# Kernel tuning notes

Hardware: AMD Instinct MI355X
Metric: run time of the kernel (lower is better)

Reference implementation:

```python
import jax, jax.numpy as jnp
from jax import lax
import numpy as np

D_MODEL = 1024
BATCH = 2
SEQ = 8192
DEPTH = 1
DEC_BATCH = 128
DEC_SEQ = 8
PAST_LEN = 2048
PAGE_SIZE = 128

D_MIX = D_MODEL
HG_HEADS = 8
HG_DK = 64
HG_DV = 64
HG_QK = HG_HEADS * HG_DK
HG_WIDTH = HG_HEADS * HG_DV
HG_CHUNK = 64
SB_HEADS = 8
SB_DH = 64
SB_WIDTH = SB_HEADS * SB_DH
SB_QBLOCK = 128
SB_SCALE = SB_DH ** -0.5
SB_BIAS_INIT = -7.0
N_MEM = 256
CA_HEADS = 4
CA_DH = D_MODEL // CA_HEADS
D_FF = 2816
CONV_W = 3
RMS_EPS = 1e-6
D_IN = 2 * HG_QK + 2 * HG_WIDTH + 3 * SB_WIDTH


def rmsnorm(x, g):
    xf = x.astype(jnp.float32)
    y = xf * lax.rsqrt(jnp.mean(xf * xf, axis=-1, keepdims=True) + RMS_EPS)
    return (y * g.astype(jnp.float32)).astype(x.dtype)


def hgrn2_recurrence(q, logf, k, v, s0, chunk):
    n, t, h, dk = q.shape
    dv = v.shape[-1]
    nc = t // chunk

    def to_chunks(a):
        return a.reshape(n, nc, chunk, h, a.shape[-1]).transpose(1, 0, 2, 3, 4)

    causal = jnp.tril(jnp.ones((chunk, chunk), dtype=bool))[None, :, :, None, None]

    def step(s, inp):
        qc, lfc, kc, vc = inp
        b = jnp.cumsum(lfc, axis=1)
        o_inter = jnp.einsum('nthk,nhkv->nthv', qc * jnp.exp(b), s)
        diff = jnp.where(causal, b[:, :, None] - b[:, None, :], 0.0)
        decay = jnp.where(causal, jnp.exp(diff), 0.0)
        att = jnp.einsum('nthk,ntshk,nshk->nhts', qc, decay, kc)
        o_intra = jnp.einsum('nhts,nshv->nthv', att, vc)
        b_last = b[:, -1]
        s_new = jnp.exp(b_last)[..., None] * s + jnp.einsum(
            'nshk,nshv->nhkv', kc * jnp.exp(b_last[:, None] - b), vc)
        return s_new, o_inter + o_intra

    s_t, o = lax.scan(step, s0, (to_chunks(q), to_chunks(logf), to_chunks(k), to_chunks(v)))
    return o.transpose(1, 0, 2, 3, 4).reshape(n, t, h, dv), s_t


def sb_attend(q, k, v, bias, q_pos, k_pos):
    z = jnp.einsum('nqhd,nkhd->nhqk', q.astype(jnp.float32), k.astype(jnp.float32)) * SB_SCALE
    z = z + bias.astype(jnp.float32)[None, :, None, None]
    strict = (k_pos[None, :] < q_pos[:, None])[None, None]
    c = jnp.where(strict, jax.nn.log_sigmoid(-z), 0.0)
    later = lax.cumsum(c, axis=3, reverse=True) - c
    a = jnp.where(strict, jnp.exp(jax.nn.log_sigmoid(z) + later), 0.0)
    return jnp.einsum('nhqk,nkhd->nqhd', a, v.astype(jnp.float32))


def stick_breaking(q, k, v, bias, q_offset):
    n, t, h, d = q.shape
    qb = min(SB_QBLOCK, t)
    nb = t // qb
    k_pos = jnp.arange(k.shape[1])

    def one_block(i):
        q_blk = lax.dynamic_slice_in_dim(q, i * qb, qb, axis=1)
        q_pos = q_offset + i * qb + jnp.arange(qb)
        return sb_attend(q_blk, k, v, bias, q_pos, k_pos)

    o = lax.map(one_block, jnp.arange(nb))
    return o.transpose(1, 0, 2, 3, 4).reshape(n, t, h, d)


def token_mix(h, p, lb, s0, past_k, past_v, chunk):
    n, t, _ = h.shape
    f32 = jnp.float32
    proj = h @ p['w_in']
    sizes = [HG_QK, HG_QK, HG_WIDTH, HG_WIDTH, SB_WIDTH, SB_WIDTH, SB_WIDTH]
    cuts = [int(c) for c in np.cumsum(sizes)[:-1]]
    hq, hf, hi, hgate, sq, sk, sv = jnp.split(proj, cuts, axis=-1)
    q = hq.reshape(n, t, HG_HEADS, HG_DK).astype(f32)
    f = lb + (1.0 - lb) * jax.nn.sigmoid(hf.reshape(n, t, HG_HEADS, HG_DK).astype(f32))
    vin = hi.reshape(n, t, HG_HEADS, HG_DV).astype(f32)
    o_hg, s_t = hgrn2_recurrence(q, jnp.log(f), 1.0 - f, vin, s0.astype(f32), chunk)
    o_hg = o_hg * lax.rsqrt(jnp.mean(o_hg * o_hg, axis=-1, keepdims=True) + RMS_EPS)
    o_hg = o_hg.reshape(n, t, HG_WIDTH) * p['hg_norm'].astype(f32) * jax.nn.silu(hgate.astype(f32))
    qs = sq.reshape(n, t, SB_HEADS, SB_DH)
    ks = sk.reshape(n, t, SB_HEADS, SB_DH)
    vs = sv.reshape(n, t, SB_HEADS, SB_DH)
    if past_k is None:
        keys, vals, offset = ks, vs, 0
    else:
        keys = jnp.concatenate([past_k.astype(ks.dtype), ks], axis=1)
        vals = jnp.concatenate([past_v.astype(vs.dtype), vs], axis=1)
        offset = past_k.shape[1]
    o_sb = stick_breaking(qs, keys, vals, p['sb_bias'], offset).reshape(n, t, SB_WIDTH)
    mixed = jnp.concatenate([o_hg, o_sb], axis=-1).astype(h.dtype) @ p['w_o']
    return mixed, s_t, ks, vs


def cross_attend(h, mk, mv, p):
    n, t, _ = h.shape
    q = (h @ p['w_cq']).reshape(n, t, CA_HEADS, CA_DH)
    s = jnp.einsum('nthd,nmhd->nhtm', q.astype(jnp.float32), mk.astype(jnp.float32)) * (CA_DH ** -0.5)
    pr = jax.nn.softmax(s, axis=-1)
    o = jnp.einsum('nhtm,nmhd->nthd', pr, mv.astype(jnp.float32))
    return o.reshape(n, t, CA_HEADS * CA_DH).astype(h.dtype) @ p['w_co']


def conv_ffn(h, p, buf):
    t = h.shape[1]
    u = h @ p['w_up']
    ext = jnp.concatenate([buf.astype(u.dtype), u], axis=1)
    c = p['conv_b'] + sum(p['conv_w'][j] * ext[:, j:j + t] for j in range(CONV_W))
    gate, val = jnp.split(c, 2, axis=-1)
    y = (jax.nn.gelu(gate, approximate=True) * val) @ p['w_down']
    return y, ext[:, t:]


def layer_forward(x, p, lb, s0, past_k, past_v, buf, mk, mv, chunk):
    mixed, s_t, k_new, v_new = token_mix(rmsnorm(x, p['g_mix_pre']), p, lb, s0, past_k, past_v, chunk)
    x = x + rmsnorm(mixed, p['g_mix_post'])
    x = x + rmsnorm(cross_attend(rmsnorm(x, p['g_ca_pre']), mk, mv, p), p['g_ca_post'])
    y, buf_new = conv_ffn(rmsnorm(x, p['g_ffn_pre']), p, buf)
    x = x + rmsnorm(y, p['g_ffn_post'])
    return x, s_t, k_new, v_new, buf_new


def memory_kv(mem, g, w_ck, w_cv):
    n = mem.shape[0]
    mn = rmsnorm(mem, g)
    mk = (mn @ w_ck).reshape(n, N_MEM, CA_HEADS, CA_DH)
    mv = (mn @ w_cv).reshape(n, N_MEM, CA_HEADS, CA_DH)
    return mk, mv


def setup_inputs(seed: int = 0) -> dict:
    key = jax.random.key(seed)
    ks = jax.random.split(key, 32)
    f32 = jnp.float32

    def nrm(k, shape, scale):
        return jax.random.normal(k, shape, f32) * scale

    def gain(k, shape):
        return 1.0 + 0.1 * jax.random.normal(k, shape, f32)

    n_pages = PAST_LEN // PAGE_SIZE
    n_pool = (DEC_BATCH * n_pages * 5) // 4
    perm = jax.random.permutation(ks[0], n_pool)
    page_table = perm[:DEC_BATCH * n_pages].reshape(DEC_BATCH, n_pages).astype(jnp.int32)
    return {
        'x_prompt': nrm(ks[1], (BATCH, SEQ, D_MODEL), 1.0),
        'x_sample': nrm(ks[2], (DEC_BATCH, DEC_SEQ, D_MODEL), 1.0),
        'cache_sb_k': nrm(ks[3], (DEPTH, n_pool, PAGE_SIZE, SB_HEADS, SB_DH), 1.0),
        'cache_sb_v': nrm(ks[4], (DEPTH, n_pool, PAGE_SIZE, SB_HEADS, SB_DH), 1.0),
        'state_hgrn': nrm(ks[5], (DEPTH, DEC_BATCH, HG_HEADS, HG_DK, HG_DV), 0.5),
        'state_ffn_conv': nrm(ks[6], (DEPTH, DEC_BATCH, CONV_W - 1, 2 * D_FF), 1.0),
        'cache_mem_k': nrm(ks[7], (DEPTH, DEC_BATCH, N_MEM, CA_HEADS, CA_DH), 1.0),
        'cache_mem_v': nrm(ks[8], (DEPTH, DEC_BATCH, N_MEM, CA_HEADS, CA_DH), 1.0),
        'page_table': page_table,
        'mem_prompt': nrm(ks[9], (BATCH, N_MEM, D_MODEL), 1.0),
        'w_in': nrm(ks[10], (DEPTH, D_MODEL, D_IN), D_MODEL ** -0.5),
        'hg_norm': gain(ks[11], (DEPTH, HG_WIDTH)),
        'hg_lb': nrm(ks[12], (DEPTH + 1, HG_QK), 0.5),
        'sb_bias': SB_BIAS_INIT + nrm(ks[29], (DEPTH, SB_HEADS), 0.5),
        'w_o': nrm(ks[13], (DEPTH, D_MIX, D_MODEL), D_MIX ** -0.5),
        'g_mix_pre': gain(ks[14], (DEPTH, D_MODEL)),
        'g_mix_post': gain(ks[15], (DEPTH, D_MODEL)),
        'g_ca_pre': gain(ks[16], (DEPTH, D_MODEL)),
        'g_ca_post': gain(ks[17], (DEPTH, D_MODEL)),
        'g_mem': gain(ks[18], (DEPTH, D_MODEL)),
        'w_cq': nrm(ks[19], (DEPTH, D_MODEL, D_MODEL), D_MODEL ** -0.5),
        'w_ck': nrm(ks[20], (DEPTH, D_MODEL, D_MODEL), D_MODEL ** -0.5),
        'w_cv': nrm(ks[21], (DEPTH, D_MODEL, D_MODEL), D_MODEL ** -0.5),
        'w_co': nrm(ks[22], (DEPTH, D_MODEL, D_MODEL), D_MODEL ** -0.5),
        'g_ffn_pre': gain(ks[23], (DEPTH, D_MODEL)),
        'g_ffn_post': gain(ks[24], (DEPTH, D_MODEL)),
        'w_up': nrm(ks[25], (DEPTH, D_MODEL, 2 * D_FF), D_MODEL ** -0.5),
        'conv_w': nrm(ks[26], (DEPTH, CONV_W, 2 * D_FF), CONV_W ** -0.5),
        'conv_b': nrm(ks[27], (DEPTH, 2 * D_FF), 0.01),
        'w_down': nrm(ks[28], (DEPTH, D_FF, D_MODEL), D_FF ** -0.5),
    }


def reference(x_prompt, x_sample, cache_sb_k, cache_sb_v, state_hgrn, state_ffn_conv,
              cache_mem_k, cache_mem_v, page_table, mem_prompt,
              w_in, hg_norm, hg_lb, sb_bias, w_o, g_mix_pre, g_mix_post, g_ca_pre, g_ca_post, g_mem,
              w_cq, w_ck, w_cv, w_co, g_ffn_pre, g_ffn_post, w_up, conv_w, conv_b, w_down):
    n_prompt, seq_len, _ = x_prompt.shape
    n_dec, dec_len, _ = x_sample.shape
    n_pages = page_table.shape[1]
    past_len = n_pages * PAGE_SIZE
    lower_bounds = jnp.cumsum(jax.nn.softmax(hg_lb.astype(jnp.float32), axis=0), axis=0)

    yp, ys = x_prompt, x_sample
    kp_l, vp_l, sp_l, bp_l, mkp_l, mvp_l = [], [], [], [], [], []
    ks_l, vs_l, ss_l, bs_l = [], [], [], []
    for l in range(DEPTH):
        p = {'w_in': w_in[l], 'hg_norm': hg_norm[l], 'sb_bias': sb_bias[l], 'w_o': w_o[l],
             'g_mix_pre': g_mix_pre[l], 'g_mix_post': g_mix_post[l],
             'g_ca_pre': g_ca_pre[l], 'g_ca_post': g_ca_post[l],
             'w_cq': w_cq[l], 'w_co': w_co[l],
             'g_ffn_pre': g_ffn_pre[l], 'g_ffn_post': g_ffn_post[l],
             'w_up': w_up[l], 'conv_w': conv_w[l], 'conv_b': conv_b[l], 'w_down': w_down[l]}
        lb = lower_bounds[l].reshape(HG_HEADS, HG_DK)

        mk_p, mv_p = memory_kv(mem_prompt, g_mem[l], w_ck[l], w_cv[l])
        s0_p = jnp.zeros((n_prompt, HG_HEADS, HG_DK, HG_DV), jnp.float32)
        buf_p = jnp.zeros((n_prompt, CONV_W - 1, 2 * D_FF), x_prompt.dtype)
        yp, s_p, k_p, v_p, nb_p = layer_forward(yp, p, lb, s0_p, None, None, buf_p,
                                                mk_p, mv_p, min(HG_CHUNK, seq_len))

        past_k = cache_sb_k[l][page_table].reshape(n_dec, past_len, SB_HEADS, SB_DH)
        past_v = cache_sb_v[l][page_table].reshape(n_dec, past_len, SB_HEADS, SB_DH)
        ys, s_s, k_s, v_s, nb_s = layer_forward(ys, p, lb, state_hgrn[l], past_k, past_v,
                                                state_ffn_conv[l], cache_mem_k[l], cache_mem_v[l],
                                                dec_len)

        kp_l.append(k_p); vp_l.append(v_p); sp_l.append(s_p); bp_l.append(nb_p)
        mkp_l.append(mk_p); mvp_l.append(mv_p)
        ks_l.append(k_s); vs_l.append(v_s); ss_l.append(s_s); bs_l.append(nb_s)

    return (yp, ys,
            jnp.stack(kp_l), jnp.stack(vp_l), jnp.stack(sp_l), jnp.stack(bp_l),
            jnp.stack(mkp_l), jnp.stack(mvp_l),
            jnp.stack(ks_l), jnp.stack(vs_l), jnp.stack(ss_l), jnp.stack(bs_l))
```

## Files before the change

kernel.hip:

```cpp
#include <hip/hip_runtime.h>
#include <cstdio>
#include <cstdint>
namespace pg8 {
#define PG8_LAS __attribute__((address_space(3)))
typedef unsigned short bf16_t;
typedef short bf16x8 __attribute__((ext_vector_type(8)));
typedef float f32x4 __attribute__((ext_vector_type(4)));
typedef unsigned u32x4 __attribute__((ext_vector_type(4)));
constexpr int BM = 256, BK = 64, HALF = 128, HTB = HALF * BK * 2  , STAGE_BYTES = 8 * HTB, NXCD = 8, WGM = 8;

__host__ __device__ __forceinline__ int lds_byte(int r, int c) { const int st = (r >> 4) * 2 + (c >> 5), rr = r & 15, cc = c & 31, ob = rr * 64 + cc * 2; return st * 1024 + (ob ^ (((ob >> 9) & 1) << 5)); }
__host__ __device__ __forceinline__ void stage_rc(int b, int& R, int& C) { const int st = b / 1024, sb = b % 1024, swz = sb ^ (((sb >> 9) & 1) << 5); R = (st >> 1) * 16 + swz / 64; C = (st & 1) * 32 + (swz % 64) / 2; }
__host__ __device__ __forceinline__ int perm32(int rho) { const int n = rho >> 4, i = rho & 15; return 8 * (i >> 2) + 4 * n + (i & 3); }

struct Unit { int pm, pn; };
struct Gemm { const bf16_t* A; const bf16_t* Bt; int M, N, K; };

struct StaticOrder {
    int nM, nN, nwg, G, c;
    __host__ __device__ void init(int M, int N, int G_, int c_) { nM = M / BM; nN = N / BM; nwg = nM * nN; G = G_; c = c_; }
    __host__ __device__ bool next(int i, Unit& u) const {
        const long L = (long)i * G + c; if (L >= nwg) return false;
        int wgid = (int)L; { const int q = nwg / NXCD, r = nwg % NXCD, xcd = wgid % NXCD, off = wgid / NXCD; wgid = (xcd < r ? xcd * (q + 1) : r * (q + 1) + (xcd - r) * q) + off; }
        const int nig = WGM * nN, gid = wgid / nig, fm = gid * WGM, gsz = (nM - fm) < WGM ? (nM - fm) : WGM;
// ... 750 lines not shown
    bf16x8s qf[2][4]; float bias2[2];
#pragma unroll
    for (int a = 0; a < 2; ++a) { bias2[a] = ((const float*)C.in[I_SBB])[h0 + a] * LOG2E;
#pragma unroll
        for (int ks = 0; ks < 4; ++ks) { qf[a][ks] = (bf16x8s){0, 0, 0, 0, 0, 0, 0, 0}; if (r32 < TDEC) qf[a][ks] = *(const bf16x8s*)(SQ + (size_t)(MP + n * TDEC + r32) * HW + (h0 + a) * HD + 16 * ks + 8 * hi); } }
    f32x16 o0[2], o1[2]; float Cc[2] = {1.f, 1.f};
#pragma unroll
    for (int a = 0; a < 2; ++a)
#pragma unroll
        for (int r = 0; r < 16; ++r) { o0[a][r] = 0.f; o1[a][r] = 0.f; }
    const int kap = 16 * ((r32 >> 2) & 1) + (r32 & 3) + 4 * (r32 >> 3);
    const LAS bf16* Kp = Kt + kap * SB_RS + 8 * hi;
    const int gi = lane >> 4, i16 = lane & 15;
    const LAS bf16* Vp = Vt + (16 * hi + (i16 >> 2)) * SB_RS + 16 * (gi & 1) + (i16 & 3) * 4;
    const int srow = lane >> 4, sch = lane & 15;
    if (half == 1) {
#pragma unroll
        for (int a = 0; a < 2; ++a) {
#pragma unroll
            for (int it = 0; it < 8; ++it) { const int row = it * 4 + srow; v2u kw = {0u, 0u}, vw = {0u, 0u};
                if (row < TDEC) { kw = *(const v2u*)(SK + (size_t)(MP + n * TDEC + row) * HW + (h0 + a) * HD + sch * 4); vw = *(const v2u*)(SV + (size_t)(MP + n * TDEC + row) * HW + (h0 + a) * HD + sch * 4); }
                *(LAS v2u*)(Kt + row * SB_RS + sch * 4) = kw; *(LAS v2u*)(Vt + row * SB_RS + sch * 4) = vw; }
            LDS_WAIT();
            sb_subtile(Kp, Vp, qf[a], bias2[a], true, PAST + 16 * hi, qpos, hi, Cc[a], o0[a], o1[a]);
            LDS_WAIT();
        }
    }
    const int pg_hi = half ? NPAGES - 1 : NPAGES / 2 - 1, nsteps = (NPAGES / 2) * 4 * 2;
    f32x4 rk[8], rv[8];
    { const size_t base = (((size_t)pt[n * NPAGES + pg_hi] * PAGE + 96 + srow) * NH + h0) * HD + sch * 4;
#pragma unroll
      for (int it = 0; it < 8; ++it) { rk[it] = *(const f32x4*)(ck + base + (size_t)it * 4 * NH * HD); rv[it] = *(const f32x4*)(cv + base + (size_t)it * 4 * NH * HD); } }
    for (int st = 0; st < nsteps; st += 2) {
#pragma unroll
        for (int a = 0; a < 2; ++a) {
#pragma unroll
            for (int it = 0; it < 8; ++it) { const int row = it * 4 + srow;
                const v2u kw = {pk_bf16(rk[it].x, rk[it].y), pk_bf16(rk[it].z, rk[it].w)}, vw = {pk_bf16(rv[it].x, rv[it].y), pk_bf16(rv[it].z, rv[it].w)};
                *(LAS v2u*)(Kt + row * SB_RS + sch * 4) = kw; *(LAS v2u*)(Vt + row * SB_RS + sch * 4) = vw; }
            const int s2 = st + a + 1;
            if (s2 < nsteps) { const int sg = s2 >> 1, pg = pg_hi - (sg >> 2), sub = 3 - (sg & 3);
                const size_t base = (((size_t)pt[n * NPAGES + pg] * PAGE + 32 * sub + srow) * NH + h0 + (s2 & 1)) * HD + sch * 4;
#pragma unroll
                for (int it = 0; it < 8; ++it) { rk[it] = *(const f32x4*)(ck + base + (size_t)it * 4 * NH * HD); rv[it] = *(const f32x4*)(cv + base + (size_t)it * 4 * NH * HD); } }
            LDS_WAIT();
            sb_subtile(Kp, Vp, qf[a], bias2[a], false, 0, qpos, hi, Cc[a], o0[a], o1[a]);
            LDS_WAIT();
        }
    }
#pragma unroll
    for (int a = 0; a < 2; ++a) {
        float* po = PO + ((size_t)(n * 2 + half) * NH + h0 + a) * TDEC * HD;
#pragma unroll
        for (int r = 0; r < 4; ++r) { po[(r + 4 * hi) * HD + r32] = o0[a][r]; po[(r + 4 * hi) * HD + 32 + r32] = o1[a][r]; }
        if (lane < TDEC) PC[((size_t)(n * 2 + half) * NH + h0 + a) * TDEC + lane] = Cc[a];
    }
}
__device__ __forceinline__ void sbs_role(const Ctx& C) {
    for (int it = blockIdx.x; it < NDEC * 2; it += gridDim.x) sbs_item4(C, it >> 1, it & 1);
}
__device__ __forceinline__ void sbs_combine(const Ctx& C) {
    const float* PO = (const float*)(C.ws + WS_SBP); const float* PC = PO + (size_t)NDEC * 2 * NH * TDEC * HD; bf16* OMIX = (bf16*)(C.ws + WS_OMIX);
    const int gt = C.gw * 64 + C.lane, ngt = C.ngw * 64;
    for (int e = gt; e < NDEC * NH * TDEC * HD; e += ngt) {
        const int d = e & 63, q = (e >> 6) & 7, h = (e >> 9) & 7, n = e >> 12;
        const size_t i1 = ((size_t)(n * 2 + 1) * NH + h) * TDEC + q, i0 = ((size_t)(n * 2) * NH + h) * TDEC + q;
        OMIX[(size_t)(MP + n * TDEC + q) * DM + HW + h * HD + d] = f2bf(PO[i1 * HD + d] + PC[i1] * PO[i0 * HD + d]);
    }
}
constexpr int CA_KRS = 264, CA_VRS = 288;
constexpr int CA_KT = 64 * CA_KRS, CA_VT = 64 * CA_VRS;
__device__ __forceinline__ void ca_unit(const Ctx& C, int b, int hh, int qblk) {
    const bf16* QCA = (const bf16*)(C.ws + WS_QCA); const bf16* MK = (const bf16*)(C.ws + WS_MK); const bf16* MV = (const bf16*)(C.ws + WS_MV); bf16* OCA = (bf16*)(C.ws + WS_OMIX);
    const int tid = C.tid, lane = C.lane, r32 = lane & 31, hi = lane >> 5, w = C.wave, gi = lane >> 4, i16 = lane & 15;
    LAS bf16* Kl = (LAS bf16*)(C.lds + RING_OFF); LAS bf16* Vl = Kl + 2 * CA_KT; LAS float* wsf = (LAS float*)(Vl + 2 * CA_VT) + w * 32;
    const size_t qrow = (size_t)b * SEQ + 256 * qblk + 32 * w;
    bf16x8s qf[16];
#pragma unroll
    for (int ks = 0; ks < 16; ++ks) qf[ks] = *(const bf16x8s*)(QCA + (qrow + r32) * DM + hh * CAD + 16 * ks + 8 * hi);
    const bf16* gk = MK + (size_t)(b * NMEM) * DM + hh * CAD; const bf16* gv = MV + (size_t)(b * NMEM) * DM + hh * CAD;
    v4u rg[4];
#define CA_LOAD(i) do { const bf16* src_ = ((i) < 4 ? gk : gv) + (size_t)(((i) & 3) * 64) * DM; _Pragma("unroll") for (int p_ = 0; p_ < 4; ++p_) { const int id_ = tid + 512 * p_; rg[p_] = *(const v4u*)(src_ + (size_t)(id_ >> 5) * DM + (id_ & 31) * 8); } } while (0)
#define CA_WRITE(i) do { _Pragma("unroll") for (int p_ = 0; p_ < 4; ++p_) { const int id_ = tid + 512 * p_; if ((i) < 4) *(LAS v4u*)(Kl + ((i) & 1) * CA_KT + (id_ >> 5) * CA_KRS + (id_ & 31) * 8) = rg[p_]; else *(LAS v4u*)(Vl + ((i) & 1) * CA_VT + (id_ >> 5) * CA_VRS + (id_ & 31) * 8) = rg[p_]; } } while (0)
    CA_LOAD(0); CA_WRITE(0); __syncthreads();
    f32x16 s[8];
#pragma unroll
    for (int j = 0; j < 8; ++j)
#pragma unroll
        for (int r = 0; r < 16; ++r) s[j][r] = 0.f;
#pragma unroll
    for (int kt = 0; kt < 4; ++kt) {
        if (kt < 3) CA_LOAD(kt + 1);
        const LAS bf16* Kc = Kl + (kt & 1) * CA_KT + r32 * CA_KRS + 8 * hi;
#pragma unroll
        for (int sub = 0; sub < 2; ++sub)
#pragma unroll
            for (int ks = 0; ks < 16; ++ks) { const bf16x8s kf = *(const LAS bf16x8s*)(Kc + sub * 32 * CA_KRS + 16 * ks); s[2 * kt + sub] = mfma32(kf, qf[ks], s[2 * kt + sub]); }
        if (kt < 3) { CA_WRITE(kt + 1); } __syncthreads();
    }
    float mx = s[0][0];
#pragma unroll
    for (int j = 0; j < 8; ++j)
#pragma unroll
        for (int r = 0; r < 16; ++r) mx = fmaxf(mx, s[j][r]);
    mx = fmaxf(mx, __shfl_xor(mx, 32));
    float l = 0.f;
#pragma unroll
    for (int j = 0; j < 8; ++j)
#pragma unroll
        for (int r = 0; r < 16; ++r) { s[j][r] = __builtin_amdgcn_exp2f(s[j][r] - mx); l += s[j][r]; }
    l += __shfl_xor(l, 32);
    if (hi == 0) wsf[r32] = l;
    bf16x8s pa[8][2];
#pragma unroll
    for (int j = 0; j < 8; ++j)
#pragma unroll
        for (int s2 = 0; s2 < 2; ++s2) { const v4u ww = {pk_bf16(s[j][8 * s2], s[j][8 * s2 + 1]), pk_bf16(s[j][8 * s2 + 2], s[j][8 * s2 + 3]), pk_bf16(s[j][8 * s2 + 4], s[j][8 * s2 + 5]), pk_bf16(s[j][8 * s2 + 6], s[j][8 * s2 + 7])}; pa[j][s2] = __builtin_bit_cast(bf16x8s, ww); }
    CA_LOAD(4); CA_WRITE(4); __syncthreads();
    f32x16 o[8];
#pragma unroll
    for (int j = 0; j < 8; ++j)
#pragma unroll
        for (int r = 0; r < 16; ++r) o[j][r] = 0.f;
#pragma unroll
    for (int kt = 0; kt < 4; ++kt) {
        if (kt >= 1 && kt < 3) CA_LOAD(kt + 5);
        const LAS bf16* Vc = Vl + (kt & 1) * CA_VT + (4 * hi + (i16 >> 2)) * CA_VRS + 16 * (gi & 1) + (i16 & 3) * 4;
#pragma unroll
        for (int sub = 0; sub < 2; ++sub)
#pragma unroll
            for (int s2 = 0; s2 < 2; ++s2)
#pragma unroll
                for (int dt = 0; dt < 8; ++dt) { const LAS bf16* vb = Vc + (32 * sub + 16 * s2) * CA_VRS + 32 * dt; const bf16x8s vf = cat8(tr4(vb), tr4(vb + 8 * CA_VRS)); o[dt] = mfma32(pa[2 * kt + sub][s2], vf, o[dt]); }
        if (kt == 0) CA_LOAD(5);
        if (kt < 3) { CA_WRITE(kt + 5); }
        __syncthreads();
    }
#undef CA_LOAD
#undef CA_WRITE
    float rl[16];
#pragma unroll
    for (int r = 0; r < 16; ++r) rl[r] = 1.f / wsf[sb_crow(r, hi)];
    bf16* orow = OCA + qrow * DM + hh * CAD + r32;
#pragma unroll
    for (int r = 0; r < 16; ++r) { const int q = sb_crow(r, hi);
#pragma unroll
        for (int dt = 0; dt < 8; ++dt) orow[(size_t)q * DM + 32 * dt] = f2bf(o[dt][r] * rl[r]); }
}
__device__ __forceinline__ void cas_item(const Ctx& C, int n, int hh) {
    const bf16* QCA = (const bf16*)(C.ws + WS_QCA); const float* cmk = (const float*)C.in[I_MK]; const float* cmv = (const float*)C.in[I_MV]; bf16* OCA = (bf16*)(C.ws + WS_OMIX);
    const int tid = C.tid, lane = C.lane, r32 = lane & 31, hi = lane >> 5, w = C.wave, gi = lane >> 4, i16 = lane & 15;
    LAS bf16* Vt = (LAS bf16*)(C.lds + RING_OFF) + w * (32 * CA_VRS);
    LAS float* part = (LAS float*)(C.lds + RING_OFF);
    LAS float* red = (LAS float*)(C.lds + RING_OFF + 8 * 32 * CA_VRS * 2);
    bf16x8s qf[16];
#pragma unroll
    for (int ks = 0; ks < 16; ++ks) { qf[ks] = (bf16x8s){0, 0, 0, 0, 0, 0, 0, 0}; if (r32 < TDEC) qf[ks] = *(const bf16x8s*)(QCA + (size_t)(MP + n * TDEC + r32) * DM + hh * CAD + 16 * ks + 8 * hi); }
    f32x16 s;
#pragma unroll
    for (int r = 0; r < 16; ++r) s[r] = 0.f;
    const float* kr = cmk + ((size_t)(n * NMEM + 32 * w + r32) * CAH + hh) * CAD + 8 * hi;
#pragma unroll
    for (int kb = 0; kb < 2; ++kb) {
        f32x4 ra[8], rb[8];
#pragma unroll
        for (int k8 = 0; k8 < 8; ++k8) { ra[k8] = *(const f32x4*)(kr + 16 * (8 * kb + k8)); rb[k8] = *(const f32x4*)(kr + 16 * (8 * kb + k8) + 4); }
#pragma unroll
        for (int k8 = 0; k8 < 8; ++k8) { const v4u ww = {pk_bf16(ra[k8].x, ra[k8].y), pk_bf16(ra[k8].z, ra[k8].w), pk_bf16(rb[k8].x, rb[k8].y), pk_bf16(rb[k8].z, rb[k8].w)};
            s = mfma32(__builtin_bit_cast(bf16x8s, ww), qf[8 * kb + k8], s); }
    }
    const float* vr = cmv + ((size_t)(n * NMEM + 32 * w) * CAH + hh) * CAD + lane * 4;
#pragma unroll
    for (int vb = 0; vb < 2; ++vb) {
        f32x4 rvv[16];
#pragma unroll
        for (int j = 0; j < 16; ++j) rvv[j] = *(const f32x4*)(vr + (size_t)(16 * vb + j) * CAH * CAD);
#pragma unroll
        for (int j = 0; j < 16; ++j) { const v2u ww = {pk_bf16(rvv[j].x, rvv[j].y), pk_bf16(rvv[j].z, rvv[j].w)}; *(LAS v2u*)(Vt + (16 * vb + j) * CA_VRS + lane * 4) = ww; }
    }
    float mx = s[0];
#pragma unroll
    for (int r = 1; r < 16; ++r) mx = fmaxf(mx, s[r]);
    mx = fmaxf(mx, __shfl_xor(mx, 32));
    if (lane < TDEC) red[w * TDEC + lane] = mx;
    LDS_WAIT(); __syncthreads();
    { float m2 = red[(r32 & 7)];
#pragma unroll
      for (int ww = 1; ww < 8; ++ww) m2 = fmaxf(m2, red[ww * TDEC + (r32 & 7)]);
      mx = m2; }
    float l = 0.f;
#pragma unroll
    for (int r = 0; r < 16; ++r) { s[r] = __builtin_amdgcn_exp2f(s[r] - mx); l += s[r]; }
    l += __shfl_xor(l, 32);
    if (lane < TDEC) red[64 + w * TDEC + lane] = l;
    bf16x8s pa[2];
#pragma unroll
    for (int s2 = 0; s2 < 2; ++s2) { const v4u ww = {pk_bf16(s[8 * s2], s[8 * s2 + 1]), pk_bf16(s[8 * s2 + 2], s[8 * s2 + 3]), pk_bf16(s[8 * s2 + 4], s[8 * s2 + 5]), pk_bf16(s[8 * s2 + 6], s[8 * s2 + 7])}; pa[s2] = __builtin_bit_cast(bf16x8s, ww); }
    LDS_WAIT();
    f32x16 o[8];
#pragma unroll
    for (int j = 0; j < 8; ++j)
#pragma unroll
        for (int r = 0; r < 16; ++r) o[j][r] = 0.f;
    const LAS bf16* Vc = Vt + (4 * hi + (i16 >> 2)) * CA_VRS + 16 * (gi & 1) + (i16 & 3) * 4;
#pragma unroll
    for (int s2 = 0; s2 < 2; ++s2)
#pragma unroll
        for (int dt = 0; dt < 8; ++dt) { const LAS bf16* vb = Vc + 16 * s2 * CA_VRS + 32 * dt; const bf16x8s vf = cat8(tr4(vb), tr4(vb + 8 * CA_VRS)); o[dt] = mfma32(pa[s2], vf, o[dt]); }
    LDS_WAIT(); __syncthreads();
#pragma unroll
    for (int r = 0; r < 4; ++r)
#pragma unroll
        for (int dt = 0; dt < 8; ++dt) part[(w * TDEC + r + 4 * hi) * CAD + 32 * dt + r32] = o[dt][r];
    LDS_WAIT(); __syncthreads();
    { const int q = tid >> 6, d0 = (tid & 63) * 4;
      float lt = 0.f;
#pragma unroll
      for (int ww = 0; ww < 8; ++ww) lt += red[64 + ww * TDEC + q];
      f32x4 a = {0.f, 0.f, 0.f, 0.f};
#pragma unroll
      for (int ww = 0; ww < 8; ++ww) a += *(const LAS f32x4*)(part + (ww * TDEC + q) * CAD + d0);
      const float il = 1.f / lt; const v2u ow = {pk_bf16(a.x * il, a.y * il), pk_bf16(a.z * il, a.w * il)};
      *(v2u*)(OCA + (size_t)(MP + n * TDEC + q) * DM + hh * CAD + d0) = ow; }
    LDS_WAIT(); __syncthreads();
}
__device__ __forceinline__ void ca_phase(const Ctx& C) {
    for (int it = blockIdx.x; it < NDEC * CAH; it += gridDim.x) cas_item(C, it >> 2, it & 3);
    const int G = gridDim.x, bid = blockIdx.x; const int vcu = (G % 8 == 0) ? (bid % 8) * (G / 8) + bid / 8 : bid;
    for (int u = vcu; u < NBATCH * CAH * 32; u += G) ca_unit(C, u >> 7, (u >> 5) & 3, u & 31);
}
__device__ __forceinline__ void hgrn_chain(const Ctx& C, int rowbase, int T, int h, const float* S0, float* Sout) {
    const float* LF = (const float*)(C.ws + WS_LF); const bf16* QH = (const bf16*)(C.ws + WS_QH); const bf16* VH = (const bf16*)(C.ws + WS_VH); const bf16* GH = (const bf16*)(C.ws + WS_GH);
    bf16* OMIX = (bf16*)(C.ws + WS_OMIX); const float* hgn = (const float*)C.in[I_HGN];
    const int lane = C.lane; const float gn = hgn[h * HD + lane];
    float S[64];
#pragma unroll
    for (int k = 0; k < 64; ++k) S[k] = S0 ? S0[k * 64 + lane] : 0.f;
    for (int t = 0; t < T; ++t) {
        const size_t off = (size_t)(rowbase + t) * HW + h * HD + lane;
        const float fk = __expf(LF[off]), kk = 1.f - fk, qk = bf2f(QH[off]), vd = bf2f(VH[off]), g = bf2f(GH[off]);
        float o = 0.f;
#pragma unroll
        for (int k = 0; k < 64; ++k) { const float f_ = rdlane(fk, k), k_ = rdlane(kk, k), q_ = rdlane(qk, k); S[k] = f_ * S[k] + k_ * vd; o += S[k] * q_; }
        const float r = rsqrtf(wave_sum(o * o) * (1.f / HD) + RMS_EPS);
        OMIX[(size_t)(rowbase + t) * DM + h * HD + lane] = f2bf(o * r * gn * (g / (1.f + __expf(-g))));
    }
#pragma unroll
    for (int k = 0; k < 64; ++k) Sout[k * 64 + lane] = S[k];
}
template <bool SAMPLE>
__device__ __forceinline__ void sb_query(const Ctx& C, int row, int h, int nkeys, int seq  ) {
    const bf16* SQ = (const bf16*)(C.ws + WS_SQ); const bf16* SK = (const bf16*)(C.ws + WS_SK); const bf16* SV = (const bf16*)(C.ws + WS_SV);
    const float* ck = (const float*)C.in[I_CK]; const float* cv = (const float*)C.in[I_CV]; const int* pt = (const int*)C.in[I_PT];
    bf16* OMIX = (bf16*)(C.ws + WS_OMIX);
    const int lane = C.lane; const float bias2 = ((const float*)C.in[I_SBB])[h] * LOG2E;
    float q[64];
    { const v4u* qp = (const v4u*)(SQ + (size_t)row * HW + h * HD);
#pragma unroll
      for (int c = 0; c < 8; ++c) { const v4u w = qp[c]; q[8 * c] = bflo(w.x); q[8 * c + 1] = bfhi(w.x); q[8 * c + 2] = bflo(w.y); q[8 * c + 3] = bfhi(w.y); q[8 * c + 4] = bflo(w.z); q[8 * c + 5] = bfhi(w.z); q[8 * c + 6] = bflo(w.w); q[8 * c + 7] = bfhi(w.w); } }
    float Cc = 1.f, o = 0.f;
    for (int base = nkeys > 0 ? ((nkeys - 1) & ~63) : -1; base >= 0; base -= 64) {
        const int j = base + lane; const bool valid = j < nkeys; const int jc = valid ? j : nkeys - 1;
        float z = 0.f;
        if (SAMPLE && jc < PAST) {
            const float* kr = ck + (((size_t)pt[seq * NPAGES + (jc >> 7)] * PAGE + (jc & 127)) * NH + h) * HD;
#pragma unroll
            for (int c = 0; c < 16; ++c) { const f32x4 w = ((const f32x4*)kr)[c]; z += q[4 * c] * w.x + q[4 * c + 1] * w.y + q[4 * c + 2] * w.z + q[4 * c + 3] * w.w; }
        } else {
            const size_t krow = SAMPLE ? (size_t)(MP + seq * TDEC + (jc - PAST)) : (size_t)seq * SEQ + jc;
            const v4u* kr = (const v4u*)(SK + krow * HW + h * HD);
#pragma unroll
            for (int c = 0; c < 8; ++c) { const v4u w = kr[c]; z += q[8 * c] * bflo(w.x) + q[8 * c + 1] * bfhi(w.x) + q[8 * c + 2] * bflo(w.y) + q[8 * c + 3] * bfhi(w.y) + q[8 * c + 4] * bflo(w.z) + q[8 * c + 5] * bfhi(w.z) + q[8 * c + 6] * bflo(w.w) + q[8 * c + 7] * bfhi(w.w); }
        }
        const float u = valid ? exp2f(z + bias2) : 0.f;
        float incl = 1.f / (1.f + u);
#pragma unroll
        for (int off = 1; off < 64; off <<= 1) { const float y = __shfl_down(incl, off); if (lane + off < 64) incl *= y; }
        const float a = u * incl * Cc;
        Cc *= __shfl(incl, 0);
        const int nk = nkeys - base < 64 ? nkeys - base : 64;
        for (int jj = 0; jj < nk; ++jj) {
            const float aj = __shfl(a, jj); const int jk = base + jj; float vv;
            if (SAMPLE && jk < PAST) vv = cv[(((size_t)pt[seq * NPAGES + (jk >> 7)] * PAGE + (jk & 127)) * NH + h) * HD + lane];
            else { const size_t vrow = SAMPLE ? (size_t)(MP + seq * TDEC + (jk - PAST)) : (size_t)seq * SEQ + jk; vv = bf2f(SV[vrow * HW + h * HD + lane]); }
            o += aj * vv;
        }
    }
    OMIX[(size_t)row * DM + HW + h * HD + lane] = f2bf(o);
}
__device__ __forceinline__ void p2_mix1(const Ctx& C) {
    for (int cid = C.gw; cid < NBATCH * NH * (SEQ / 64); cid += C.ngw) hgrn_h1(C, cid);
    const int w = C.gw, nw = C.ngw;
    for (int i = w; i < NDEC * NH; i += nw) { const int n = i / NH, h = i % NH; hgrn_chain(C, MP + n * TDEC, TDEC, h, (const float*)C.in[I_SH] + (size_t)i * 4096, C.out + O_HS + (size_t)i * 4096); }
    volatile LAS unsigned* gcnt = (volatile LAS unsigned*)(C.lds + MISC_OFF) + 16;
    if (C.tid == 0) *gcnt = 0u;
    LDS_WAIT(); __syncthreads();
    if (C.wave < 4) { sb_prompt_role(C, gcnt, 0u); if constexpr (PROBE_PH == 120) sb_prompt_role(C, gcnt, 1u); } else { sbs_role(C); if constexpr (PROBE_PH == 121) sbs_role(C); }
    __syncthreads();
}
__device__ __forceinline__ void p4_mix3(const Ctx& C) {
    for (int cid = C.gw; cid < NBATCH * NH * (SEQ / 64); cid += C.ngw) hgrn_h3(C, cid);
}

__device__ __forceinline__ void thin_row(const float* xin, const bf16* br, const float* gpost, float* xout, const float* gpre, bf16* hrow, int lane) {
    const f32x4* xr = (const f32x4*)xin + lane; const v2u* bp = (const v2u*)br + lane; const f32x4* gp = (const f32x4*)gpost + lane;
    f32x4 b[4]; float s = 0.f;
#pragma unroll
    for (int j = 0; j < 4; ++j) { const v2u w = bp[64 * j]; b[j] = (f32x4){bflo(w.x), bfhi(w.x), bflo(w.y), bfhi(w.y)}; s += (b[j].x * b[j].x + b[j].y * b[j].y) + (b[j].z * b[j].z + b[j].w * b[j].w); }
    const float r = rsqrtf(wave_sum(s) * (1.f / DM) + RMS_EPS);
    float s2 = 0.f;
#pragma unroll
    for (int j = 0; j < 4; ++j) { b[j] = xr[64 * j] + b[j] * r * gp[64 * j]; s2 += (b[j].x * b[j].x + b[j].y * b[j].y) + (b[j].z * b[j].z + b[j].w * b[j].w); }
    f32x4* xo = (f32x4*)xout + lane;
#pragma unroll
    for (int j = 0; j < 4; ++j) xo[64 * j] = b[j];
    if (hrow) {
        const float r2 = rsqrtf(wave_sum(s2) * (1.f / DM) + RMS_EPS); const f32x4* g2 = (const f32x4*)gpre + lane; v2u* o8 = (v2u*)hrow + lane;
#pragma unroll
        for (int j = 0; j < 4; ++j) { const f32x4 gg = g2[64 * j]; v2u w; w.x = pk_bf16(b[j].x * r2 * gg.x, b[j].y * r2 * gg.y); w.y = pk_bf16(b[j].z * r2 * gg.z, b[j].w * r2 * gg.w); o8[64 * j] = w; }
    }
}
template <int WHICH>
__device__ __forceinline__ void p_thin(const Ctx& C) {
    const bf16* BR = (const bf16*)(C.ws + WS_BR); bf16* H = (bf16*)(C.ws + WS_H);
    float* X1 = (float*)(C.ws + WS_X1); float* X2 = (float*)(C.ws + WS_X2);
    const float* gpost = (const float*)C.in[WHICH == 0 ? I_GMIXPOST : WHICH == 1 ? I_GCAPOST : I_GFFNPOST];
    const float* gpre = (const float*)C.in[WHICH == 0 ? I_GCAPRE : I_GFFNPRE];
    for (int m = C.gw; m < MT; m += C.ngw) {
        const float* xin; float* xout;
        if (WHICH == 0) { xin = m < MP ? (const float*)C.in[I_XP] + (size_t)m * DM : (const float*)C.in[I_XS] + (size_t)(m - MP) * DM; xout = X1 + (size_t)m * DM; }
        else if (WHICH == 1) { xin = X1 + (size_t)m * DM; xout = X2 + (size_t)m * DM; }
        else { xin = X2 + (size_t)m * DM; xout = m < MP ? C.out + O_YP + (size_t)m * DM : C.out + O_YS + (size_t)(m - MP) * DM; }
        thin_row(xin, BR + (size_t)m * DM, gpost, xout, gpre, WHICH == 2 ? nullptr : H + (size_t)m * DM, C.lane);
    }
}

__device__ __forceinline__ void p6_naive(const Ctx& C) {
    const bf16* QCA = (const bf16*)(C.ws + WS_QCA); const bf16* MK = (const bf16*)(C.ws + WS_MK); const bf16* MV = (const bf16*)(C.ws + WS_MV);
    const float* cmk = (const float*)C.in[I_MK]; const float* cmv = (const float*)C.in[I_MV]; bf16* OCA = (bf16*)(C.ws + WS_OMIX);
    const int lane = C.lane;
    for (int it = C.gw; it < MT * CAH; it += C.ngw) {
        const int row = it >> 2, h = it & 3;
        const v2u qw = *((const v2u*)(QCA + (size_t)row * DM + h * CAD) + lane);
        const float q0 = bflo(qw.x), q1 = bfhi(qw.x), q2 = bflo(qw.y), q3 = bfhi(qw.y);
        float mx = -1e30f, l = 0.f, o0 = 0.f, o1 = 0.f, o2 = 0.f, o3 = 0.f;
        for (int m = 0; m < NMEM; ++m) {
            float k0, k1, k2, k3, v0, v1, v2, v3;
            if (row < MP) { const size_t off = ((size_t)((row >> 13) * NMEM + m)) * DM + h * CAD; const v2u kw = *((const v2u*)(MK + off) + lane), vw = *((const v2u*)(MV + off) + lane);
                k0 = bflo(kw.x); k1 = bfhi(kw.x); k2 = bflo(kw.y); k3 = bfhi(kw.y); v0 = bflo(vw.x); v1 = bfhi(vw.x); v2 = bflo(vw.y); v3 = bfhi(vw.y); }
            else { const size_t off = ((size_t)(((row - MP) >> 3) * NMEM + m)) * DM + h * CAD; const f32x4 kw = *((const f32x4*)(cmk + off) + lane), vw = *((const f32x4*)(cmv + off) + lane);
                k0 = kw.x; k1 = kw.y; k2 = kw.z; k3 = kw.w; v0 = vw.x; v1 = vw.y; v2 = vw.z; v3 = vw.w; }
            const float s = wave_sum(q0 * k0 + q1 * k1 + q2 * k2 + q3 * k3);
            const float mn = fmaxf(mx, s), sc = exp2f(mx - mn), p = exp2f(s - mn);
            l = l * sc + p; o0 = o0 * sc + p * v0; o1 = o1 * sc + p * v1; o2 = o2 * sc + p * v2; o3 = o3 * sc + p * v3; mx = mn;
        }
        const float il = 1.f / l; v2u w; w.x = pk_bf16(o0 * il, o1 * il); w.y = pk_bf16(o2 * il, o3 * il);
        *((v2u*)(OCA + (size_t)row * DM + h * CAD) + lane) = w;
    }
}

__device__ __forceinline__ float gelu_tanh(float x) { return x / (1.f + __expf(-1.5957691216057308f * (x + 0.044715f * x * x * x))); }
__device__ __forceinline__ void ld8(const bf16* p, float (&v)[8]) { const v4u w = *(const v4u*)p; v[0] = bflo(w.x); v[1] = bfhi(w.x); v[2] = bflo(w.y); v[3] = bfhi(w.y); v[4] = bflo(w.z); v[5] = bfhi(w.z); v[6] = bflo(w.w); v[7] = bfhi(w.w); }
__device__ __forceinline__ void ld8f(const float* p, float (&v)[8]) { const f32x4 a = *(const f32x4*)p, b = *(const f32x4*)(p + 4); v[0] = a.x; v[1] = a.y; v[2] = a.z; v[3] = a.w; v[4] = b.x; v[5] = b.y; v[6] = b.z; v[7] = b.w; }
__device__ __forceinline__ void p10_convgate(const Ctx& C) {
    const bf16* U = (const bf16*)(C.ws + WS_U); bf16* G = (bf16*)(C.ws + WS_G); const float* FIX = (const float*)(C.ws + WS_FIX); const float* UL = (const float*)(C.ws + WS_ULAST);
    const float* cw = (const float*)C.in[I_CONVW]; const float* cb = (const float*)C.in[I_CONVB]; const float* sc = (const float*)C.in[I_SC];
    constexpr int NCH = DFF / 8, NSI = NDEC * NCH, NFX = (MP / 256) * 2 * NCH;
    const int gt = C.gw * 64 + C.lane, ngt = C.ngw * 64;
    for (int it = gt; it < NSI + NFX; it += ngt) {
        if (it < NSI) {
            const int n = it / NCH, c = (it % NCH) * 8, row0 = MP + n * TDEC, cp = 256 * (c >> 7) + (c & 127);
            float m1[2][8], m2[2][8], w0[2][8], w1[2][8], w2[2][8], bb[2][8];
#pragma unroll
            for (int hf = 0; hf < 2; ++hf) { ld8f(sc + ((size_t)n * 2 + 1) * DFF2 + c + hf * DFF, m1[hf]); ld8f(sc + ((size_t)n * 2) * DFF2 + c + hf * DFF, m2[hf]);
                ld8f(cw + c + hf * DFF, w0[hf]); ld8f(cw + DFF2 + c + hf * DFF, w1[hf]); ld8f(cw + 2 * DFF2 + c + hf * DFF, w2[hf]); ld8f(cb + c + hf * DFF, bb[hf]); }
#pragma unroll
            for (int r = 0; r < TDEC; ++r) {
                float u[2][8], res[2][8];
                ld8(U + (size_t)(row0 + r) * DFF2 + cp, u[0]); ld8(U + (size_t)(row0 + r) * DFF2 + cp + 128, u[1]);
#pragma unroll
                for (int hf = 0; hf < 2; ++hf)
#pragma unroll
                    for (int e = 0; e < 8; ++e) { res[hf][e] = bb[hf][e] + w0[hf][e] * m2[hf][e] + w1[hf][e] * m1[hf][e] + w2[hf][e] * u[hf][e]; m2[hf][e] = m1[hf][e]; m1[hf][e] = u[hf][e]; }
                v4u o;
                o.x = pk_bf16(gelu_tanh(res[0][0]) * res[1][0], gelu_tanh(res[0][1]) * res[1][1]); o.y = pk_bf16(gelu_tanh(res[0][2]) * res[1][2], gelu_tanh(res[0][3]) * res[1][3]);
                o.z = pk_bf16(gelu_tanh(res[0][4]) * res[1][4], gelu_tanh(res[0][5]) * res[1][5]); o.w = pk_bf16(gelu_tanh(res[0][6]) * res[1][6], gelu_tanh(res[0][7]) * res[1][7]);
                *(v4u*)(G + (size_t)(row0 + r) * DFF + c) = o;
            }
        } else {
            const int j = it - NSI, pr = j / NCH, c = (j % NCH) * 8, pm = pr >> 1, rr = pr & 1;
            float res[2][8];
#pragma unroll
            for (int hf = 0; hf < 2; ++hf) {
                ld8f(FIX + (size_t)pr * DFF2 + c + hf * DFF, res[hf]);
                if (pm & 31) {
                    float a1[8], w0[8]; ld8f(UL + (size_t)((pm - 1) * 2 + 1) * DFF2 + c + hf * DFF, a1); ld8f(cw + c + hf * DFF, w0);
                    if (rr == 0) { float a2[8], w1[8]; ld8f(UL + (size_t)((pm - 1) * 2) * DFF2 + c + hf * DFF, a2); ld8f(cw + DFF2 + c + hf * DFF, w1);
#pragma unroll
                        for (int e = 0; e < 8; ++e) res[hf][e] += w0[e] * a2[e] + w1[e] * a1[e];
                    } else {
#pragma unroll
                        for (int e = 0; e < 8; ++e) res[hf][e] += w0[e] * a1[e];
                    }
                }
            }
            v4u o;
            o.x = pk_bf16(gelu_tanh(res[0][0]) * res[1][0], gelu_tanh(res[0][1]) * res[1][1]); o.y = pk_bf16(gelu_tanh(res[0][2]) * res[1][2], gelu_tanh(res[0][3]) * res[1][3]);
            o.z = pk_bf16(gelu_tanh(res[0][4]) * res[1][4], gelu_tanh(res[0][5]) * res[1][5]); o.w = pk_bf16(gelu_tanh(res[0][6]) * res[1][6], gelu_tanh(res[0][7]) * res[1][7]);
            *(v4u*)(G + (size_t)(pm * 256 + rr) * DFF + c) = o;
        }
    }
}
enum { PH_PRO = 0, PH_INPROJ, PH_MIX1, PH_SCAN, PH_MIX3, PH_OPROJ, PH_THIN0, PH_CQ, PH_CA, PH_CO, PH_THIN1, PH_UP, PH_CONV, PH_DOWN, PH_THIN2, NPH };
#ifndef MK_ONE_LAUNCH
#define MK_ONE_LAUNCH 1
#endif
__global__ void __launch_bounds__(NTHREADS, 2) fwd(Args args) {
    extern __shared__ __attribute__((aligned(16))) unsigned char lds_raw[];
    Ctx C;
    C.in = args.in; C.out = args.out; C.ws = args.ws; C.lds = (LAS unsigned char*)lds_raw;
    C.tid = threadIdx.x; C.lane = C.tid & 63; C.wave = __builtin_amdgcn_readfirstlane(C.tid >> 6);
    C.gw = blockIdx.x * NWAVES + C.wave; C.ngw = gridDim.x * NWAVES;
    const int G = gridDim.x, bid = blockIdx.x;
    volatile LAS unsigned* MISC = (volatile LAS unsigned*)(C.lds + MISC_OFF);
    for (int u = C.tid; u < (LDS_BYTES - LDSCTL_OFF) / 4; u += NTHREADS) ((LAS unsigned*)(C.lds + LDSCTL_OFF))[u] = 0u;
    __syncthreads();
    const int lo = args.ph_lo, hi = args.ph_hi;
    XcdBarrier bar; bar.bar = (unsigned*)(C.ws + WS_CTL) + CW_BAR; bar.x = 0; bar.st = nullptr;
    bar = xcd_barrier_post((unsigned*)(C.ws + WS_CTL) + CW_BAR, MISC + 8);
#define IN(k) (lo <= (k) && (k) < hi)
#define SEAM(k) do { if (IN(k) && IN((k) + 1)) xcd_barrier(bar); } while (0)
#define PHASE(k, ...) do { if (IN(k)) { __VA_ARGS__ if constexpr (PROBE_PH == (k)) { __VA_ARGS__ } } } while (0)
    bf16* H = (bf16*)(C.ws + WS_H);
    PHASE(PH_PRO, p0_prologue(C);); SEAM(PH_PRO);
    PHASE(PH_INPROJ, { pg8::Gemm g{H, (const bf16*)(C.ws + WS_WIN), MT, DIN, DM}; pg8::StaticOrder S; S.init(MT, DIN, G, bid);
          pg8::EpiInProj E{(bf16*)(C.ws + WS_QH), (bf16*)(C.ws + WS_VH), (bf16*)(C.ws + WS_GH), (bf16*)(C.ws + WS_SQ), (bf16*)(C.ws + WS_SK), (bf16*)(C.ws + WS_SV), (float*)(C.ws + WS_LF),
                           (const float*)(C.ws + WS_LB), C.out + O_KP, C.out + O_VP, C.out + O_KS, C.out + O_VS, SQ_SCALE};
          pg8::gemm_phase<pg8::EpiInProj, pg8::StaticOrder, true, true>(C.lds + RING_OFF, g, S, E); }
        { pg8::Gemm g{(const bf16*)(C.ws + WS_MN), (const bf16*)(C.ws + WS_WCKV), NBATCH * NMEM, 2 * DM, DM}; pg8::StaticOrder S; S.init(NBATCH * NMEM, 2 * DM, G, (bid + G - 184 % G) % G);
          pg8::EpiMemKV E{(bf16*)(C.ws + WS_MK), (bf16*)(C.ws + WS_MV), C.out + O_MKP, C.out + O_MVP};
          pg8::gemm_phase<pg8::EpiMemKV, pg8::StaticOrder, true, true>(C.lds + RING_OFF, g, S, E); }); SEAM(PH_INPROJ);
    PHASE(PH_MIX1, p2_mix1(C);); SEAM(PH_MIX1);
    PHASE(PH_SCAN, hgrn_h2(C); sbs_combine(C);); SEAM(PH_SCAN);
    PHASE(PH_MIX3, p4_mix3(C);); SEAM(PH_MIX3);
    PHASE(PH_OPROJ, pg8::Gemm g{(const bf16*)(C.ws + WS_OMIX), (const bf16*)(C.ws + WS_WO), MT, DM, DM}; pg8::StaticOrder S; S.init(MT, DM, G, bid);
        pg8::EpiStore<false> E{(bf16*)(C.ws + WS_BR), DM, 1.f, nullptr};
        pg8::gemm_phase<pg8::EpiStore<false>, pg8::StaticOrder, true, true>(C.lds + RING_OFF, g, S, E);); SEAM(PH_OPROJ);
    PHASE(PH_THIN0, p_thin<0>(C);); SEAM(PH_THIN0);
    PHASE(PH_CQ, pg8::Gemm g{H, (const bf16*)(C.ws + WS_WCQ), MT, DM, DM}; pg8::StaticOrder S; S.init(MT, DM, G, bid);
        pg8::EpiStore<false> E{(bf16*)(C.ws + WS_QCA), DM, CQ_SCALE, nullptr};
        pg8::gemm_phase<pg8::EpiStore<false>, pg8::StaticOrder, true, true>(C.lds + RING_OFF, g, S, E);); SEAM(PH_CQ);
    PHASE(PH_CA, ca_phase(C);); SEAM(PH_CA);
    PHASE(PH_CO, pg8::Gemm g{(const bf16*)(C.ws + WS_OMIX), (const bf16*)(C.ws + WS_WCO), MT, DM, DM}; pg8::StaticOrder S; S.init(MT, DM, G, bid);
        pg8::EpiStore<false> E{(bf16*)(C.ws + WS_BR), DM, 1.f, nullptr};
        pg8::gemm_phase<pg8::EpiStore<false>, pg8::StaticOrder, true, true>(C.lds + RING_OFF, g, S, E);); SEAM(PH_CO);
    PHASE(PH_THIN1, p_thin<1>(C);); SEAM(PH_THIN1);
    PHASE(PH_UP, pg8::Gemm g{H, (const bf16*)(C.ws + WS_WUP), MT, DFF2, DM}; pg8::StaticOrder S; S.init(MT, DFF2, G, bid);
        pg8::EpiUpConv E{(bf16*)(C.ws + WS_G), (bf16*)(C.ws + WS_U), C.out, (float*)(C.ws + WS_FIX), (float*)(C.ws + WS_ULAST), (const float*)C.in[I_CONVW], (const float*)C.in[I_CONVB], (LAS float*)(C.lds + XB_OFF)};
        pg8::gemm_phase<pg8::EpiUpConv, pg8::StaticOrder, true, true>(C.lds + RING_OFF, g, S, E);); SEAM(PH_UP);
    PHASE(PH_CONV, p10_convgate(C);); SEAM(PH_CONV);
    PHASE(PH_DOWN, pg8::Gemm g{(const bf16*)(C.ws + WS_G), (const bf16*)(C.ws + WS_WDN), MT, DM, DFF}; pg8::StaticOrder S; S.init(MT, DM, G, bid);
        pg8::EpiStore<false> E{(bf16*)(C.ws + WS_BR), DM, 1.f, nullptr};
        pg8::gemm_phase<pg8::EpiStore<false>, pg8::StaticOrder, true, true>(C.lds + RING_OFF, g, S, E);); SEAM(PH_DOWN);
    PHASE(PH_THIN2, p_thin<2>(C););
#undef IN
#undef PHASE
#undef SEAM
}

extern "C" void kernel_launch(void* const* d_in, const int* in_sizes, int n_in, void* d_out, int out_size, void* d_ws, size_t ws_size, hipStream_t stream) {
    static int grid = 0;
    if (grid == 0) {
        if (n_in != N_IN || (size_t)out_size != O_END || ws_size < WS_END) { fprintf(stderr, "kernel_launch: unexpected problem: n_in %d out %d ws %zu\n", n_in, out_size, ws_size); grid = -1; return; }
        int dev = 0, cus = 0, per_cu = 0;
        if (hipGetDevice(&dev) != hipSuccess || hipDeviceGetAttribute(&cus, hipDeviceAttributeMultiprocessorCount, dev) != hipSuccess) { grid = -1; return; }
        if (hipFuncSetAttribute((const void*)fwd, hipFuncAttributeMaxDynamicSharedMemorySize, LDS_BYTES) != hipSuccess) { fprintf(stderr, "kernel_launch: hipFuncSetAttribute failed\n"); grid = -1; return; }
        if (hipOccupancyMaxActiveBlocksPerMultiprocessor(&per_cu, (const void*)fwd, NTHREADS, LDS_BYTES) != hipSuccess || per_cu < 1) fprintf(stderr, "kernel_launch: occupancy query says %d\n", per_cu);
        (void)hipGetLastError();
        grid = cus;
    }
    if (grid < 0) return;
    (void)hipMemsetAsync((char*)d_ws + WS_CTL, 0, CTL_ZERO_BYTES, stream);
    Args a{};
    for (int i = 0; i < N_IN; ++i) a.in[i] = d_in[i];
    a.out = (float*)d_out; a.ws = (unsigned char*)d_ws;
    a.ph_lo = 0; a.ph_hi = NPH;
    hipLaunchKernelGGL(fwd, dim3(grid), dim3(NTHREADS), LDS_BYTES, stream, a);
}
```

Baseline: 1.432 ms.

## Split decode rows off big GEMMs into split-K mini GEMM tiles

The out-proj, cross-attn query, cross-attn out and FFN down GEMMs now run their 256-tile path only over the prompt rows (MP). The decode rows (1024 = 128x8) go to a new mini_gemm with 64x64 tiles, split-K across 8 waves and reduced through LDS. This gives 256 small tiles spread over workgroups instead of a few 256-row tiles, targeting load imbalance and tail effects in the decode slice. It adds an LDS reduction and extra barriers, and it assumes at least 256 blocks and that the ring LDS is free after the main GEMM.

After: 1.398 ms. -2.4%, faster.

```diff
diff --git a/kernel.hip b/kernel.hip
--- a/kernel.hip
+++ b/kernel.hip
@@ -1076,6 +1076,40 @@
     for (int cid = C.gw; cid < NBATCH * NH * (SEQ / 64); cid += C.ngw) hgrn_h3(C, cid);
 }
 
+
+__device__ __forceinline__ void mini_gemm(const Ctx& C, const bf16* A, const bf16* Bt, int K, bf16* O, int ldo, float scale) {
+    const int tile = blockIdx.x; if (tile >= 256) return;
+    const int lane = C.lane, i = lane & 15, g = lane >> 4, w = C.wave, tid = C.tid;
+    const int r0 = (tile >> 4) * 64, c0 = (tile & 15) * 64, kw = K >> 3, kb = w * kw;
+    const bf16* ap = A + (size_t)(r0 + i) * K + kb + 8 * g; const bf16* bp = Bt + (size_t)(c0 + i) * K + kb + 8 * g;
+    f32x4 acc[4][4];
+#pragma unroll
+    for (int mt = 0; mt < 4; ++mt)
+#pragma unroll
+        for (int nt = 0; nt < 4; ++nt) acc[mt][nt] = (f32x4){0.f, 0.f, 0.f, 0.f};
+    for (int k0 = 0; k0 < kw; k0 += 32) {
+        bf16x8s af[4], bfr[4];
+#pragma unroll
+        for (int t = 0; t < 4; ++t) { af[t] = *(const bf16x8s*)(ap + (size_t)(16 * t) * K + k0); bfr[t] = *(const bf16x8s*)(bp + (size_t)(16 * t) * K + k0); }
+#pragma unroll
+        for (int mt = 0; mt < 4; ++mt)
+#pragma unroll
+            for (int nt = 0; nt < 4; ++nt) acc[mt][nt] = mfma16(bfr[nt], af[mt], acc[mt][nt]);
+    }
+    LAS float* part = (LAS float*)(C.lds + RING_OFF) + w * 4096;
+#pragma unroll
+    for (int mt = 0; mt < 4; ++mt)
+#pragma unroll
+        for (int nt = 0; nt < 4; ++nt) *(LAS f32x4*)(part + (16 * mt + i) * 64 + 16 * nt + 4 * g) = acc[mt][nt];
+    LDS_WAIT(); __syncthreads();
+    { const int row = tid >> 3, cc = (tid & 7) * 8; const LAS float* p = (const LAS float*)(C.lds + RING_OFF) + row * 64 + cc;
+      f32x4 s0 = {0.f, 0.f, 0.f, 0.f}, s1 = {0.f, 0.f, 0.f, 0.f};
+#pragma unroll
+      for (int ww = 0; ww < 8; ++ww) { s0 += *(const LAS f32x4*)(p + ww * 4096); s1 += *(const LAS f32x4*)(p + ww * 4096 + 4); }
+      const v4u o = {pk_bf16(s0.x * scale, s0.y * scale), pk_bf16(s0.z * scale, s0.w * scale), pk_bf16(s1.x * scale, s1.y * scale), pk_bf16(s1.z * scale, s1.w * scale)};
+      *(v4u*)(O + (size_t)(r0 + row) * ldo + c0 + cc) = o; }
+    LDS_WAIT(); __syncthreads();
+}
 __device__ __forceinline__ void thin_row(const float* xin, const bf16* br, const float* gpost, float* xout, const float* gpre, bf16* hrow, int lane) {
     const f32x4* xr = (const f32x4*)xin + lane; const v2u* bp = (const v2u*)br + lane; const f32x4* gp = (const f32x4*)gpost + lane;
     f32x4 b[4]; float s = 0.f;
@@ -1217,25 +1251,29 @@
     PHASE(PH_MIX1, p2_mix1(C);); SEAM(PH_MIX1);
     PHASE(PH_SCAN, hgrn_h2(C); sbs_combine(C);); SEAM(PH_SCAN);
     PHASE(PH_MIX3, p4_mix3(C);); SEAM(PH_MIX3);
-    PHASE(PH_OPROJ, pg8::Gemm g{(const bf16*)(C.ws + WS_OMIX), (const bf16*)(C.ws + WS_WO), MT, DM, DM}; pg8::StaticOrder S; S.init(MT, DM, G, bid);
+    PHASE(PH_OPROJ, pg8::Gemm g{(const bf16*)(C.ws + WS_OMIX), (const bf16*)(C.ws + WS_WO), MP, DM, DM}; pg8::StaticOrder S; S.init(MP, DM, G, bid);
         pg8::EpiStore<false> E{(bf16*)(C.ws + WS_BR), DM, 1.f, nullptr};
-        pg8::gemm_phase<pg8::EpiStore<false>, pg8::StaticOrder, true, true>(C.lds + RING_OFF, g, S, E);); SEAM(PH_OPROJ);
+        pg8::gemm_phase<pg8::EpiStore<false>, pg8::StaticOrder, true, true>(C.lds + RING_OFF, g, S, E);
+        mini_gemm(C, (const bf16*)(C.ws + WS_OMIX) + (size_t)MP * DM, (const bf16*)(C.ws + WS_WO), DM, (bf16*)(C.ws + WS_BR) + (size_t)MP * DM, DM, 1.f);); SEAM(PH_OPROJ);
     PHASE(PH_THIN0, p_thin<0>(C);); SEAM(PH_THIN0);
-    PHASE(PH_CQ, pg8::Gemm g{H, (const bf16*)(C.ws + WS_WCQ), MT, DM, DM}; pg8::StaticOrder S; S.init(MT, DM, G, bid);
+    PHASE(PH_CQ, pg8::Gemm g{H, (const bf16*)(C.ws + WS_WCQ), MP, DM, DM}; pg8::StaticOrder S; S.init(MP, DM, G, bid);
         pg8::EpiStore<false> E{(bf16*)(C.ws + WS_QCA), DM, CQ_SCALE, nullptr};
-        pg8::gemm_phase<pg8::EpiStore<false>, pg8::StaticOrder, true, true>(C.lds + RING_OFF, g, S, E);); SEAM(PH_CQ);
+        pg8::gemm_phase<pg8::EpiStore<false>, pg8::StaticOrder, true, true>(C.lds + RING_OFF, g, S, E);
+        mini_gemm(C, H + (size_t)MP * DM, (const bf16*)(C.ws + WS_WCQ), DM, (bf16*)(C.ws + WS_QCA) + (size_t)MP * DM, DM, CQ_SCALE);); SEAM(PH_CQ);
     PHASE(PH_CA, ca_phase(C);); SEAM(PH_CA);
-    PHASE(PH_CO, pg8::Gemm g{(const bf16*)(C.ws + WS_OMIX), (const bf16*)(C.ws + WS_WCO), MT, DM, DM}; pg8::StaticOrder S; S.init(MT, DM, G, bid);
+    PHASE(PH_CO, pg8::Gemm g{(const bf16*)(C.ws + WS_OMIX), (const bf16*)(C.ws + WS_WCO), MP, DM, DM}; pg8::StaticOrder S; S.init(MP, DM, G, bid);
         pg8::EpiStore<false> E{(bf16*)(C.ws + WS_BR), DM, 1.f, nullptr};
-        pg8::gemm_phase<pg8::EpiStore<false>, pg8::StaticOrder, true, true>(C.lds + RING_OFF, g, S, E);); SEAM(PH_CO);
+        pg8::gemm_phase<pg8::EpiStore<false>, pg8::StaticOrder, true, true>(C.lds + RING_OFF, g, S, E);
+        mini_gemm(C, (const bf16*)(C.ws + WS_OMIX) + (size_t)MP * DM, (const bf16*)(C.ws + WS_WCO), DM, (bf16*)(C.ws + WS_BR) + (size_t)MP * DM, DM, 1.f);); SEAM(PH_CO);
     PHASE(PH_THIN1, p_thin<1>(C);); SEAM(PH_THIN1);
     PHASE(PH_UP, pg8::Gemm g{H, (const bf16*)(C.ws + WS_WUP), MT, DFF2, DM}; pg8::StaticOrder S; S.init(MT, DFF2, G, bid);
         pg8::EpiUpConv E{(bf16*)(C.ws + WS_G), (bf16*)(C.ws + WS_U), C.out, (float*)(C.ws + WS_FIX), (float*)(C.ws + WS_ULAST), (const float*)C.in[I_CONVW], (const float*)C.in[I_CONVB], (LAS float*)(C.lds + XB_OFF)};
         pg8::gemm_phase<pg8::EpiUpConv, pg8::StaticOrder, true, true>(C.lds + RING_OFF, g, S, E);); SEAM(PH_UP);
     PHASE(PH_CONV, p10_convgate(C);); SEAM(PH_CONV);
-    PHASE(PH_DOWN, pg8::Gemm g{(const bf16*)(C.ws + WS_G), (const bf16*)(C.ws + WS_WDN), MT, DM, DFF}; pg8::StaticOrder S; S.init(MT, DM, G, bid);
+    PHASE(PH_DOWN, pg8::Gemm g{(const bf16*)(C.ws + WS_G), (const bf16*)(C.ws + WS_WDN), MP, DM, DFF}; pg8::StaticOrder S; S.init(MP, DM, G, bid);
         pg8::EpiStore<false> E{(bf16*)(C.ws + WS_BR), DM, 1.f, nullptr};
-        pg8::gemm_phase<pg8::EpiStore<false>, pg8::StaticOrder, true, true>(C.lds + RING_OFF, g, S, E);); SEAM(PH_DOWN);
+        pg8::gemm_phase<pg8::EpiStore<false>, pg8::StaticOrder, true, true>(C.lds + RING_OFF, g, S, E);
+        mini_gemm(C, (const bf16*)(C.ws + WS_G) + (size_t)MP * DFF, (const bf16*)(C.ws + WS_WDN), DFF, (bf16*)(C.ws + WS_BR) + (size_t)MP * DM, DM, 1.f);); SEAM(PH_DOWN);
     PHASE(PH_THIN2, p_thin<2>(C););
 #undef IN
 #undef PHASE
```
